# Performance work log

Measured on AMD Instinct MI355X. Metric: run time of the kernel, lower is better.

## Reference

```python
"""One layer of a bidirectional hybrid encoder with parallel head groups (Hymba-style).

A single pre-RMSNorm mixer sub-layer per layer. One combined input projection feeds two head groups:
  * group A: grouped-query softmax attention, 8 query heads / 2 kv heads, head_dim 128, per-head
    RMS-normalised q/k (QK-norm), 2-D axial rotary positions over a GRID_W-wide token grid,
    bidirectional, evaluated in 128-query blocks; output multiplied by a SiLU gate path.
  * group B: bidirectional mLSTM matrix memory, 4 heads (qk dim 128, v dim 256), exponential input
    gate, sigmoid forget gate, running-max stabiliser, chunkwise-parallel form; one scan per
    direction with separate gate parameters, directions summed, sigmoid output gate, per-head
    RMS norm, then a SiLU gate path.
Group outputs are concatenated and passed through one output projection back to the residual.

Inputs:  x_prompt (BATCH, SEQ, D_MODEL), x_sample (DEC_BATCH, DEC_SEQ, D_MODEL), weights stacked over DEPTH.
Outputs: (y_prompt (BATCH, SEQ, D_MODEL), y_sample (DEC_BATCH, DEC_SEQ, D_MODEL)).
"""
import math
import jax, jax.numpy as jnp
from jax import lax

D_MODEL = 2048
BATCH = 8
SEQ = 2048
DEPTH = 1
DEC_BATCH = 16
DEC_SEQ = 2048

D_MIX = 2048
ATTN_HEADS = 8
ATTN_KV_HEADS = 2
ATTN_HEAD_DIM = 128
ATTN_WIDTH = ATTN_HEADS * ATTN_HEAD_DIM
KV_WIDTH = ATTN_KV_HEADS * ATTN_HEAD_DIM
MLSTM_HEADS = 4
MLSTM_QK_DIM = 128
MLSTM_V_DIM = 256
MLSTM_QK_WIDTH = MLSTM_HEADS * MLSTM_QK_DIM
MLSTM_WIDTH = MLSTM_HEADS * MLSTM_V_DIM
N_GATE_COLS = 4 * MLSTM_HEADS
GRID_W = 64
ROPE_THETA = 10000.0
Q_BLOCK = 128
CHUNK = 128
EPS = 1e-6
IN_SPLITS = (ATTN_WIDTH, KV_WIDTH, KV_WIDTH, ATTN_WIDTH,
             MLSTM_QK_WIDTH, MLSTM_QK_WIDTH, MLSTM_WIDTH, MLSTM_WIDTH, MLSTM_WIDTH,
             N_GATE_COLS)
D_IN_PROJ = ATTN_WIDTH + 2 * KV_WIDTH + ATTN_WIDTH + 2 * MLSTM_QK_WIDTH + 3 * MLSTM_WIDTH + N_GATE_COLS


def rmsnorm(x, g):
    xf = x.astype(jnp.float32)
    y = xf * lax.rsqrt(jnp.mean(xf * xf, axis=-1, keepdims=True) + EPS) * g.astype(jnp.float32)
    return y.astype(x.dtype)


def axial_rope_tables(S):
    rows = S // GRID_W
    row = jnp.repeat(jnp.arange(rows), GRID_W).astype(jnp.float32)
    col = jnp.tile(jnp.arange(GRID_W), rows).astype(jnp.float32)
    nf = ATTN_HEAD_DIM // 4
    inv = 1.0 / (ROPE_THETA ** (jnp.arange(nf, dtype=jnp.float32) / nf))
    ang_r = row[:, None] * inv
    ang_c = col[:, None] * inv
    ang = jnp.concatenate([ang_r, ang_r, ang_c, ang_c], axis=-1)
    return jnp.cos(ang), jnp.sin(ang)


def apply_axial_rope(x, cos, sin):
    q = ATTN_HEAD_DIM // 4
    x1, x2, x3, x4 = x[..., :q], x[..., q:2 * q], x[..., 2 * q:3 * q], x[..., 3 * q:]
    rot = jnp.concatenate([-x2, x1, -x4, x3], axis=-1)
    return x * cos[None, :, None, :] + rot * sin[None, :, None, :]


def blocked_gqa_attention(q, k, v):
    B, S, H, D = q.shape
    G = H // ATTN_KV_HEADS
    nblk = S // Q_BLOCK
    scale = 1.0 / math.sqrt(D)
    qb = q.reshape(B, nblk, Q_BLOCK, ATTN_KV_HEADS, G, D).transpose(1, 0, 2, 3, 4, 5)

    def one_block(qi):
        s = jnp.einsum('bqkgd,bskd->bkgqs', qi, k) * scale
        p = jax.nn.softmax(s, axis=-1)
        return jnp.einsum('bkgqs,bskd->bqkgd', p, v)

    o = lax.map(one_block, qb)
    return o.transpose(1, 0, 2, 3, 4, 5).reshape(B, S, H * D)


def mlstm_chunkwise(q, k, v, i_pre, logf):
    B, H, S, dk = q.shape
    dv = v.shape[-1]
    nc = S // CHUNK

    def to_chunks(a):
        return jnp.moveaxis(a.reshape(a.shape[:2] + (nc, CHUNK) + a.shape[3:]), 2, 0)

    qc, kc, vc, ic, fc = (to_chunks(a) for a in (q, k, v, i_pre, logf))
    mask = jnp.tril(jnp.ones((CHUNK, CHUNK), dtype=bool))

    def step(carry, inp):
        C, n, m = carry
        qq, kk, vv, ii, ff = inp
        b = jnp.cumsum(ff, axis=-1)
        g = b[..., -1]
        a = b[..., :, None] - b[..., None, :] + ii[..., None, :]
        a = jnp.where(mask, a, -jnp.inf)
        inter = b + m[..., None]
        m_t = jnp.maximum(inter, jnp.max(a, axis=-1))
        w = jnp.exp(a - m_t[..., None])
        si = jnp.exp(inter - m_t)
        qk = jnp.einsum('bhtd,bhsd->bhts', qq, kk) * w
        num = jnp.einsum('bhts,bhsv->bhtv', qk, vv) + si[..., None] * jnp.einsum('bhtd,bhdv->bhtv', qq, C)
        den = jnp.sum(qk, axis=-1) + si * jnp.einsum('bhtd,bhd->bht', qq, n)
        h = num / jnp.maximum(jnp.abs(den), jnp.exp(-m_t))[..., None]
        e = g[..., None] - b + ii
        m_new = jnp.maximum(g + m, jnp.max(e, axis=-1))
        sc = jnp.exp(g + m - m_new)
        we = jnp.exp(e - m_new[..., None])
        C_new = sc[..., None, None] * C + jnp.einsum('bhs,bhsd,bhsv->bhdv', we, kk, vv)
        n_new = sc[..., None] * n + jnp.einsum('bhs,bhsd->bhd', we, kk)
        return (C_new, n_new, m_new), h

    init = (jnp.zeros((B, H, dk, dv), jnp.float32), jnp.zeros((B, H, dk), jnp.float32),
            jnp.zeros((B, H), jnp.float32))
    _, hs = lax.scan(step, init, (qc, kc, vc, ic, fc))
    return jnp.moveaxis(hs, 0, 2).reshape(B, H, S, dv)


def hybrid_layer(x, norm_g, w_in, b_gates, q_norm_g, k_norm_g, mlstm_norm_g, w_out):
    B, S, _ = x.shape
    f32 = jnp.float32
    h = rmsnorm(x, norm_g)
    proj = h @ w_in
    parts = []
    off = 0
    for size in IN_SPLITS:
        parts.append(proj[..., off:off + size])
        off += size
    aq, ak, av, az, mq, mk, mv, mo, mz, gates = parts

    cos, sin = axial_rope_tables(S)
    aq = rmsnorm(aq.reshape(B, S, ATTN_HEADS, ATTN_HEAD_DIM), q_norm_g).astype(f32)
    ak = rmsnorm(ak.reshape(B, S, ATTN_KV_HEADS, ATTN_HEAD_DIM), k_norm_g).astype(f32)
    av = av.reshape(B, S, ATTN_KV_HEADS, ATTN_HEAD_DIM).astype(f32)
    aq = apply_axial_rope(aq, cos, sin)
    ak = apply_axial_rope(ak, cos, sin)
    attn_out = blocked_gqa_attention(aq, ak, av).astype(x.dtype) * jax.nn.silu(az)

    g4 = (gates.astype(f32) + b_gates.astype(f32)).reshape(B, S, 4, MLSTM_HEADS)
    g4 = jnp.transpose(g4, (2, 0, 3, 1))
    i_f, f_f, i_b, f_b = g4[0], g4[1], g4[2], g4[3]
    mq = mq.astype(f32).reshape(B, S, MLSTM_HEADS, MLSTM_QK_DIM).transpose(0, 2, 1, 3) * (MLSTM_QK_DIM ** -0.5)
    mk = mk.astype(f32).reshape(B, S, MLSTM_HEADS, MLSTM_QK_DIM).transpose(0, 2, 1, 3)
    mv = mv.astype(f32).reshape(B, S, MLSTM_HEADS, MLSTM_V_DIM).transpose(0, 2, 1, 3)
    h_fwd = mlstm_chunkwise(mq, mk, mv, i_f, jax.nn.log_sigmoid(f_f))
    fl = lambda a: jnp.flip(a, axis=2)
    h_bwd = fl(mlstm_chunkwise(fl(mq), fl(mk), fl(mv), fl(i_b), fl(jax.nn.log_sigmoid(f_b))))
    hm = (h_fwd + h_bwd).transpose(0, 2, 1, 3)
    hm = jax.nn.sigmoid(mo.astype(f32)).reshape(B, S, MLSTM_HEADS, MLSTM_V_DIM) * hm
    hm = rmsnorm(hm, mlstm_norm_g.reshape(MLSTM_HEADS, MLSTM_V_DIM))
    mlstm_out = hm.reshape(B, S, MLSTM_WIDTH).astype(x.dtype) * jax.nn.silu(mz)

    y = jnp.concatenate([attn_out, mlstm_out], axis=-1) @ w_out
    return x + y.astype(x.dtype)


def trunk(x, norm_g, w_in, b_gates, q_norm_g, k_norm_g, mlstm_norm_g, w_out):
    for l in range(DEPTH):
        x = hybrid_layer(x, norm_g[l], w_in[l], b_gates[l], q_norm_g[l], k_norm_g[l],
                         mlstm_norm_g[l], w_out[l])
    return x


def setup_inputs(seed: int = 0) -> dict:
    key = jax.random.key(seed)
    ks = jax.random.split(key, 9)
    x_prompt = jax.random.normal(ks[0], (BATCH, SEQ, D_MODEL), jnp.float32)
    x_sample = jax.random.normal(ks[1], (DEC_BATCH, DEC_SEQ, D_MODEL), jnp.float32)
    norm_g = 1.0 + 0.02 * jax.random.normal(ks[2], (DEPTH, D_MODEL), jnp.float32)
    w_in = jax.random.normal(ks[3], (DEPTH, D_MODEL, D_IN_PROJ), jnp.float32) * (D_MODEL ** -0.5)
    fb = jnp.linspace(3.0, 6.0, MLSTM_HEADS, dtype=jnp.float32)
    zb = jnp.zeros((MLSTM_HEADS,), jnp.float32)
    gate_base = jnp.concatenate([zb, fb, zb, fb])
    b_gates = gate_base[None, :] + 0.1 * jax.random.normal(ks[4], (DEPTH, N_GATE_COLS), jnp.float32)
    q_norm_g = 1.0 + 0.02 * jax.random.normal(ks[5], (DEPTH, ATTN_HEAD_DIM), jnp.float32)
    k_norm_g = 1.0 + 0.02 * jax.random.normal(ks[6], (DEPTH, ATTN_HEAD_DIM), jnp.float32)
    mlstm_norm_g = 1.0 + 0.02 * jax.random.normal(ks[7], (DEPTH, MLSTM_WIDTH), jnp.float32)
    w_out = jax.random.normal(ks[8], (DEPTH, D_MIX, D_MODEL), jnp.float32) * (D_MIX ** -0.5)
    return {"x_prompt": x_prompt, "x_sample": x_sample, "norm_g": norm_g, "w_in": w_in,
            "b_gates": b_gates, "q_norm_g": q_norm_g, "k_norm_g": k_norm_g,
            "mlstm_norm_g": mlstm_norm_g, "w_out": w_out}


def reference(x_prompt, x_sample, norm_g, w_in, b_gates, q_norm_g, k_norm_g, mlstm_norm_g, w_out):
    y_prompt = trunk(x_prompt, norm_g, w_in, b_gates, q_norm_g, k_norm_g, mlstm_norm_g, w_out)
    y_sample = trunk(x_sample, norm_g, w_in, b_gates, q_norm_g, k_norm_g, mlstm_norm_g, w_out)
    return (y_prompt, y_sample)
```

## Files before the change

kernel.hip:

```cpp
#include <hip/hip_runtime.h>
#include <hip/hip_bf16.h>
#include <hip/hip_cooperative_groups.h>
#include <cstdio>
#include <cstdint>
#include <cmath>
namespace cg = cooperative_groups;

#ifndef HY_SEPARATE_ROPE
#define HY_SEPARATE_ROPE 0
#endif
#ifndef HY_SCHED_J
#define HY_SCHED_J 1
#endif
#ifndef HY_MLSTM_REF
#define HY_MLSTM_REF 0
#endif
#ifndef HY_N_LAUNCHES
#define HY_N_LAUNCHES 1
#endif

constexpr int SEQ = 2048, NSEQ = 24, NTOK = NSEQ * SEQ, TOK_PROMPT = 8 * SEQ, DM = 2048;
constexpr int NPROJ = 6672, NP256 = 6656;
constexpr float EPS = 1e-6f;

constexpr size_t MiB = 1u << 20;
constexpr size_t WS_CTL = 0, CTL_ZERO_BYTES = 1 * MiB;
constexpr int CW_BAR = 4096, CW_QUEUE = 8192;
constexpr size_t WS_ROPE = 1 * MiB;
constexpr size_t WS_W8T = 2 * MiB;
constexpr size_t WS_W1B = 14 * MiB;
constexpr size_t WS_WGT = 18 * MiB;
constexpr size_t WS_SW = 19 * MiB;
constexpr size_t WS_SA = 20 * MiB;
constexpr size_t WS_W2T = 30 * MiB;
constexpr size_t WS_GATES = 38 * MiB;
constexpr size_t WS_H = 42 * MiB;
constexpr size_t WS_HF = WS_H, WS_HB = WS_H + 96 * MiB;
constexpr size_t WS_MIX = 234 * MiB;
constexpr size_t DO_H8 = 0, DO_Q = 96 * MiB;
constexpr float A8_SCALE = 256.f, W8_SCALE = 512.f;
constexpr size_t WS_AK = 426 * MiB, WS_AV = 450 * MiB;
constexpr size_t WS_AZ = 474 * MiB;
constexpr size_t WS_MQ = 570 * MiB, WS_MK = 618 * MiB;
constexpr size_t WS_MV = 666 * MiB, WS_MO = 762 * MiB, WS_MZ = 858 * MiB;
constexpr size_t WS_END = 954 * MiB;

typedef unsigned short bf16;
__device__ __forceinline__ unsigned f2bf(float f) { unsigned u = __builtin_bit_cast(unsigned, f); return (u + 0x7fffu + ((u >> 16) & 1u)) >> 16; }
__device__ __forceinline__ unsigned pk2(float lo, float hi) { return f2bf(lo) | (f2bf(hi) << 16); }
__device__ __forceinline__ float bf2f(unsigned short b) { return __builtin_bit_cast(float, (unsigned)b << 16); }
__device__ __forceinline__ float bflo(unsigned w) { return __builtin_bit_cast(float, w << 16); }
__device__ __forceinline__ float bfhi(unsigned w) { return __builtin_bit_cast(float, w & 0xffff0000u); }
constexpr int NQA = 2560, NB0 = 2560, NB1 = 3584, NQ8 = 5632;
__device__ __forceinline__ unsigned pk4f8(float a, float b, float c, float d) {
    a = __builtin_fminf(__builtin_fmaxf(a, -448.f), 448.f); b = __builtin_fminf(__builtin_fmaxf(b, -448.f), 448.f); c = __builtin_fminf(__builtin_fmaxf(c, -448.f), 448.f); d = __builtin_fminf(__builtin_fmaxf(d, -448.f), 448.f);
    int w = 0; w = __builtin_amdgcn_cvt_pk_fp8_f32(a, b, w, false); w = __builtin_amdgcn_cvt_pk_fp8_f32(c, d, w, true); return (unsigned)w; }
__device__ __forceinline__ float log_sigmoid_f(float x) { return x >= 0.f ? -log1pf(expf(-x)) : x - log1pf(expf(x)); }
namespace pg8 {
#define PG8_LAS __attribute__((address_space(3)))
typedef unsigned short bf16_t;
typedef short bf16x8 __attribute__((ext_vector_type(8)));
typedef float f32x4 __attribute__((ext_vector_type(4)));
typedef unsigned u32x4 __attribute__((ext_vector_type(4)));
typedef int i32x4 __attribute__((ext_vector_type(4)));
constexpr int F8_TILES = 8;
constexpr int BM = 256, BK = 64, HALF = 128, HTB = HALF * BK * 2  , STAGE_BYTES = 8 * HTB, NXCD = 8, WGM = 8;

__host__ __device__ __forceinline__ int lds_byte(int r, int c) { const int st = (r >> 4) * 2 + (c >> 5), rr = r & 15, cc = c & 31, ob = rr * 64 + cc * 2; return st * 1024 + (ob ^ (((ob >> 9) & 1) << 5)); }
__host__ __device__ __forceinline__ void stage_rc(int b, int& R, int& C) { const int st = b / 1024, sb = b % 1024, swz = sb ^ (((sb >> 9) & 1) << 5); R = (st >> 1) * 16 + swz / 64; C = (st & 1) * 32 + (swz % 64) / 2; }
__host__ __device__ __forceinline__ int perm32(int rho) { const int n = rho >> 4, i = rho & 15; return 8 * (i >> 2) + 4 * n + (i & 3); }

struct Unit { int pm, pn; };
// ... 23 lines not shown
    PG8_LAS float* scl; const float* SA; const float* SW;
    __device__ __forceinline__ void prefetch(const Unit& u, int ui, int wid, int lane) const {
        const float* src = (wid < 4) ? SA + (size_t)u.pm * BM + wid * 64 + lane : SW + u.pn * BM + (wid - 4) * 64 + lane;
        __builtin_amdgcn_global_load_lds((const unsigned*)src, (PG8_LAS unsigned*)(scl + (ui & 1) * 512 + wid * 64), 4, 0, 0); }
    __device__ __forceinline__ void operator()(const f32x4 (&acc)[2][2][4][2], const Unit& u, int wr, int wc, int fr, int fq, int par = 0) const {
        const int pn = (MODE == 2) ? (u.pn < 10 ? u.pn : u.pn + 4) : u.pn + PN0; const int row0 = u.pm * BM + wr * 64 + fr;
        constexpr float SC = (MODE == 1) ? (1.f / 4096.f) : 1.f;
        float sa[2][4]; f32x4 sw[2][2];
        if constexpr (MODE == 2) { PG8_LAS float* T = scl + par * 512;
#pragma unroll
            for (int ai = 0; ai < 2; ++ai)
#pragma unroll
                for (int m = 0; m < 4; ++m) sa[ai][m] = T[ai * HALF + wr * 64 + m * 16 + fr];
#pragma unroll
            for (int bj = 0; bj < 2; ++bj)
#pragma unroll
                for (int n = 0; n < 2; ++n) sw[bj][n] = *(const PG8_LAS f32x4*)(T + 256 + bj * HALF + wc * 32 + 8 * fq + 4 * n); }
        auto val = [&](int ai, int bj, int m, int n) -> f32x4 {
            if constexpr (MODE == 2) { const i32x4 iv = __builtin_bit_cast(i32x4, acc[ai][bj][m][n]); const f32x4 f = {(float)iv[0], (float)iv[1], (float)iv[2], (float)iv[3]}; return f * sa[ai][m] * sw[bj][n]; }
            else return acc[ai][bj][m][n] * SC; };
        if (!HY_SEPARATE_ROPE && PN0 <= 4 && pn <= 4) {
            PG8_LAS float* gsrc = qkgL + ((pn < 4) ? 0 : 128); const int cb = 64 * (wc >> 1) + 16 * (wc & 1) + 4 * fq;
            const f32x4 g1 = *(const PG8_LAS f32x4*)(gsrc + cb), g2 = *(const PG8_LAS f32x4*)(gsrc + cb + 32);
#pragma unroll
            for (int ai = 0; ai < 2; ++ai)
#pragma unroll
                for (int m = 0; m < 4; ++m)
#pragma unroll
                    for (int bj = 0; bj < 2; ++bj) { const f32x4 a = val(ai, bj, m, 0), b = val(ai, bj, m, 1);
                        float s = ((a[0] * a[0] + a[1] * a[1]) + (a[2] * a[2] + a[3] * a[3])) + ((b[0] * b[0] + b[1] * b[1]) + (b[2] * b[2] + b[3] * b[3]));
                        s += __shfl_xor(s, 16); s += __shfl_xor(s, 32);
                        if (fq == 0) xch[((ai * HALF + wr * 64 + m * 16 + fr) * 2 + bj) * 4 + wc] = s; }
            asm volatile("s_waitcnt lgkmcnt(0)" ::: "memory"); __builtin_amdgcn_s_barrier(); asm volatile("" ::: "memory");
            bf16_t* base = (bf16_t*)(pn < 4 ? qb : ws + WS_AK); const int ldc = (pn < 4) ? 1024 : 256; const int colt = (pn < 4) ? pn * 256 : 0;
            PG8_LAS float* R = ropeL; const int j0 = 16 * (wc & 1) + 4 * fq;
#pragma unroll
            for (int ai = 0; ai < 2; ++ai)
#pragma unroll
                for (int m = 0; m < 4; ++m) { const int row = row0 + ai * HALF + m * 16; const int tl = row & (SEQ - 1); const int pos = (wc < 2) ? (tl >> 6) : (tl & 63);
                    const f32x4 cs0 = *(const PG8_LAS f32x4*)(R + (pos * 32 + j0) * 2), cs1 = *(const PG8_LAS f32x4*)(R + (pos * 32 + j0) * 2 + 4);
#pragma unroll
                    for (int bj = 0; bj < 2; ++bj) { const f32x4 pt = *(const PG8_LAS f32x4*)(xch + ((ai * HALF + wr * 64 + m * 16 + fr) * 2 + bj) * 4);
                        const float rstd = 1.f / sqrtf(((pt[0] + pt[1]) + (pt[2] + pt[3])) * (1.f / 128.f) + EPS);
                        const f32x4 y1 = val(ai, bj, m, 0) * rstd * g1, y2 = val(ai, bj, m, 1) * rstd * g2;
                        const float o10 = y1[0] * cs0[0] - y2[0] * cs0[1], o11 = y1[1] * cs0[2] - y2[1] * cs0[3], o12 = y1[2] * cs1[0] - y2[2] * cs1[1], o13 = y1[3] * cs1[2] - y2[3] * cs1[3];
                        const float o20 = y2[0] * cs0[0] + y1[0] * cs0[1], o21 = y2[1] * cs0[2] + y1[1] * cs0[3], o22 = y2[2] * cs1[0] + y1[2] * cs1[1], o23 = y2[3] * cs1[2] + y1[3] * cs1[3];
                        bf16_t* dst = base + (size_t)row * ldc + colt + bj * HALF + cb;
                        typedef unsigned u32x2v __attribute__((ext_vector_type(2)));
                        u32x2v w1, w2; w1.x = cvt_pk_bf16(o10, o11); w1.y = cvt_pk_bf16(o12, o13); w2.x = cvt_pk_bf16(o20, o21); w2.y = cvt_pk_bf16(o22, o23);
                        *(u32x2v*)dst = w1; *(u32x2v*)(dst + 32) = w2; } }
            return;
        }
        size_t off; int ldc, colt;
        if (pn < 4)       { off = 0; ldc = 1024; colt = pn * 256; }
        else if (pn == 4) { off = WS_AK;  ldc = 256;  colt = 0; }
        else if (pn == 5) { off = WS_AV;  ldc = 256;  colt = 0; }
        else if (pn < 10) { off = WS_AZ;  ldc = 1024; colt = (pn - 6) * 256; }
        else if (pn < 12) { off = WS_MQ;  ldc = 512;  colt = (pn - 10) * 256; }
        else if (pn < 14) { off = WS_MK;  ldc = 512;  colt = (pn - 12) * 256; }
        else if (pn < 18) { off = WS_MV;  ldc = 1024; colt = (pn - 14) * 256; }
        else if (pn < 22) { off = WS_MO;  ldc = 1024; colt = (pn - 18) * 256; }
        else              { off = WS_MZ;  ldc = 1024; colt = (pn - 22) * 256; }
        bf16_t* base = (bf16_t*)(pn < 4 ? qb : ws + off);
        const int col0 = colt + wc * 32 + 8 * fq;
#pragma unroll
        for (int ai = 0; ai < 2; ++ai)
#pragma unroll
            for (int m = 0; m < 4; ++m) { bf16_t* rowp = base + (size_t)(row0 + ai * HALF + m * 16) * ldc + col0;
#pragma unroll
                for (int bj = 0; bj < 2; ++bj) { const f32x4 v0 = val(ai, bj, m, 0), v1 = val(ai, bj, m, 1);
                    u32x4 w; w.x = cvt_pk_bf16(v0[0], v0[1]); w.y = cvt_pk_bf16(v0[2], v0[3]); w.z = cvt_pk_bf16(v1[0], v1[1]); w.w = cvt_pk_bf16(v1[2], v1[3]);
                    *(u32x4*)(rowp + bj * HALF) = w; } }
    }
};
struct EpiNull { static constexpr bool PERM = true, AFTER_DRAIN = false, PREFETCH = false; static constexpr int NSTORE = 0;
    __device__ __forceinline__ void operator()(const f32x4 (&acc)[2][2][4][2], const Unit& u, int wr, int wc, int fr, int fq) const {
#pragma unroll
        for (int ai = 0; ai < 2; ++ai)
#pragma unroll
            for (int bj = 0; bj < 2; ++bj)
#pragma unroll
                for (int m = 0; m < 4; ++m) asm volatile("" :: "v"(acc[ai][bj][m][0]), "v"(acc[ai][bj][m][1])); } };
struct EpiOut {
// ... 127 lines not shown
            for (int b = 0; b < 2; ++b)
#pragma unroll
                for (int m = 0; m < 4; ++m)
#pragma unroll
                    for (int n = 0; n < 2; ++n) { acc[a][b][m][n] = (f32x4){0.f, 0.f, 0.f, 0.f}; if constexpr (MODE != 0) asm volatile("" : "+v"(acc[a][b][m][n])); }
        cur = nxt; cA = nA; cB = nB; ++ui;
        if constexpr (ALIGN_EPI) { if (wr == 1) PG8_BAR; }
    }
    PG8_WAIT_V(0);
    if constexpr (!ALIGN_EPI) { if (wr == 0) PG8_BAR; }
    PG8_BAR;
    if constexpr (Epi::AFTER_DRAIN) { E.fused(acc, cur, wr, wc, fr, fq, lds, wid, lane); S.done(cur); }
#undef PG8_SA
#undef PG8_SB
#undef PG8_STAGE
#undef PG8_LDA
#undef PG8_LDB
#undef PG8_MMA
#undef PG8_MMAW_F8
#undef PG8_MMAW_BF
#undef PG8_MMA_F8
#undef PG8_MMA_I8
#undef PG8_MMA_BF
#undef PG8_CAT8
#undef PG8_WAIT_V
#undef PG8_WAIT_L
#undef PG8_BAR
#undef PG8_SCHED
}
}
namespace attn {
using bf16 = __hip_bfloat16;
constexpr int   D = 128, NW = 8, QBLK = 32, KVBLK = 64;
constexpr float SCALE = 0.088388347648318440f;
constexpr float THR = 8.f;
constexpr int SDEPTH = 2;
constexpr int LDQ = 1024, LDK = 256, LDO = 4096, LDZ = 1024;
constexpr size_t SHM_V = KVBLK * D * 2, SHM_K = KVBLK * D * 2, SHM_ATTN = 2 * SHM_V + 2 * SHM_K + NW * 64 * 4;
using bf16x8 = __attribute__((ext_vector_type(8))) short;
using s16x4  = __attribute__((ext_vector_type(4))) short;
using f32x16 = __attribute__((ext_vector_type(16))) float;
using f32x8  = __attribute__((ext_vector_type(8))) float;
using u32x4  = __attribute__((ext_vector_type(4))) unsigned;
#define KSWZ(row, colB) ((row) * 256 + ((colB) ^ (((row) & 7) << 4)))
#define SBAR() __builtin_amdgcn_sched_barrier(0)
__device__ __forceinline__ int crow(int r, int hi) { return (r & 3) + 8 * (r >> 2) + 4 * hi; }
__device__ __forceinline__ unsigned cvtpk(float lo, float hi) {
  unsigned r; asm volatile("v_cvt_pk_bf16_f32 %0, %1, %2" : "=v"(r) : "v"(lo), "v"(hi)); return r;
}
template <typename TIn> struct Stage;
template <> struct Stage<bf16>  { using T = bf16x8;
  __device__ static __forceinline__ T ld8(const bf16* p) { return *reinterpret_cast<const bf16x8*>(p); }
  __device__ static __forceinline__ bf16x8 tobf(T x) { return x; } };
template <> struct Stage<float> { using T = f32x8;
  __device__ static __forceinline__ T ld8(const float* p) { return *reinterpret_cast<const f32x8*>(p); }
  __device__ static __forceinline__ bf16x8 tobf(T x) {
    u32x4 w = {cvtpk(x[0], x[1]), cvtpk(x[2], x[3]), cvtpk(x[4], x[5]), cvtpk(x[6], x[7])}; return *reinterpret_cast<bf16x8*>(&w); } };

__device__ __forceinline__ void partialSM(f32x16& p0, f32x16& p1, float& m_reg, float& mn, float& alpha) {
  constexpr float C = SCALE * 1.4426950408889634f;
  float pmax = p0[0]; for (int r = 1; r < 16; ++r) pmax = fmaxf(pmax, p0[r]); for (int r = 0; r < 16; ++r) pmax = fmaxf(pmax, p1[r]);
  { auto rr = __builtin_amdgcn_permlane32_swap(__float_as_uint(pmax), __float_as_uint(pmax), false, false);
    pmax = fmaxf(__uint_as_float(rr[0]), __uint_as_float(rr[1])); }
  if (__builtin_expect(__all(pmax - m_reg <= THR / SCALE), 1)) { mn = m_reg; alpha = 1.f; }
  else { mn = fmaxf(m_reg, pmax); alpha = __builtin_amdgcn_exp2f((m_reg - mn) * C); m_reg = mn; }
  float mnC = -mn * C;
  for (int r = 0; r < 16; ++r) p0[r] = fmaf(p0[r], C, mnC); for (int r = 0; r < 16; ++r) p1[r] = fmaf(p1[r], C, mnC);
  for (int r = 0; r < 16; ++r) p0[r] = __builtin_amdgcn_exp2f(p0[r]);
}
__device__ __forceinline__ void finishSM(f32x16& p0, f32x16& p1, float alpha, float& l_reg, bf16x8& pa0, bf16x8& pa1, bf16x8& pa2, bf16x8& pa3) {
  for (int r = 0; r < 16; ++r) p1[r] = __builtin_amdgcn_exp2f(p1[r]);
  float ps = 0; for (int r = 0; r < 16; ++r) ps += p0[r]; for (int r = 0; r < 16; ++r) ps += p1[r];
  { auto rr = __builtin_amdgcn_permlane32_swap(__float_as_uint(ps), __float_as_uint(ps), false, false);
    ps = __uint_as_float(rr[0]) + __uint_as_float(rr[1]); }
  l_reg = l_reg * alpha + ps;
#define PK4(P, BASE, OUT) do { unsigned a0 = cvtpk(P[BASE + 0], P[BASE + 1]), a1 = cvtpk(P[BASE + 2], P[BASE + 3]);   \
    unsigned b0 = cvtpk(P[BASE + 4], P[BASE + 5]), b1 = cvtpk(P[BASE + 6], P[BASE + 7]);                              \
    auto r0 = __builtin_amdgcn_permlane32_swap(a0, b0, false, false); auto r1 = __builtin_amdgcn_permlane32_swap(a1, b1, false, false); \
    u32x4 w = {r0[0], r1[0], r0[1], r1[1]}; OUT = *reinterpret_cast<bf16x8*>(&w); } while (0)
  PK4(p0, 0, pa0); PK4(p0, 8, pa1); PK4(p1, 0, pa2); PK4(p1, 8, pa3);
#undef PK4
}
__device__ __forceinline__ void qkt(f32x16& p0, f32x16& p1, const bf16* Ks, const bf16x8* qr, int r32, int hi) {
  p0 = f32x16{}; p1 = f32x16{};
  for (int d0 = 0; d0 < 8; ++d0) { int cb = (d0 * 16 + hi * 8) * 2;
    bf16x8 b0 = *reinterpret_cast<const bf16x8*>((const char*)Ks + KSWZ(r32, cb));
    bf16x8 b1 = *reinterpret_cast<const bf16x8*>((const char*)Ks + KSWZ(32 + r32, cb));
    p0 = __builtin_amdgcn_mfma_f32_32x32x16_bf16(b0, qr[d0], p0, 0, 0, 0);
    p1 = __builtin_amdgcn_mfma_f32_32x32x16_bf16(b1, qr[d0], p1, 0, 0, 0); }
}
__device__ __forceinline__ int v_st(int k, int c) { const int kk = (k & ~0xC) | ((k & 4) << 1) | ((k & 8) >> 1); return ((kk >> 3) * 4 + (c >> 5)) * 512 + ((kk & 7) * 32 + (c & 31)) * 2; }
__device__ __forceinline__ int v_rd_base(int lane) { return ((lane & 3) << 3) | (((lane >> 2) & 3) << 6) | (((lane >> 4) & 1) << 5) | (((lane >> 5) & 1) << 8); }
constexpr int v_rd_off(int d0, int ks, int half) { return d0 * 512 + ks * 4096 + half * 2048; }
template <int OFF> __device__ __forceinline__ s16x4 tr_read(int vb) {
  s16x4 r; asm volatile("ds_read_b64_tr_b16 %0, %1 offset:%2" : "=&v"(r) : "v"(vb), "i"(OFF) : "memory"); return r;
}
template <int D0> __device__ __forceinline__ void pv_one(f32x16& od, int vb, bf16x8 pa0, bf16x8 pa1, bf16x8 pa2, bf16x8 pa3) {
  const s16x4 l0 = tr_read<v_rd_off(D0, 0, 0)>(vb), h0 = tr_read<v_rd_off(D0, 0, 1)>(vb), l1 = tr_read<v_rd_off(D0, 1, 0)>(vb), h1 = tr_read<v_rd_off(D0, 1, 1)>(vb);
  const s16x4 l2 = tr_read<v_rd_off(D0, 2, 0)>(vb), h2 = tr_read<v_rd_off(D0, 2, 1)>(vb), l3 = tr_read<v_rd_off(D0, 3, 0)>(vb), h3 = tr_read<v_rd_off(D0, 3, 1)>(vb);
  asm volatile("s_waitcnt lgkmcnt(0)" ::: "memory"); SBAR();
#define PK(L, H) (bf16x8){L[0], L[1], L[2], L[3], H[0], H[1], H[2], H[3]}
  od = __builtin_amdgcn_mfma_f32_32x32x16_bf16(pa0, PK(l0, h0), od, 0, 0, 0);
  od = __builtin_amdgcn_mfma_f32_32x32x16_bf16(pa1, PK(l1, h1), od, 0, 0, 0);
  od = __builtin_amdgcn_mfma_f32_32x32x16_bf16(pa2, PK(l2, h2), od, 0, 0, 0);
  od = __builtin_amdgcn_mfma_f32_32x32x16_bf16(pa3, PK(l3, h3), od, 0, 0, 0);
#undef PK
}
__device__ __forceinline__ void pv_d0(f32x16* o, int vb, bf16x8 pa0, bf16x8 pa1, bf16x8 pa2, bf16x8 pa3) {
  pv_one<0>(o[0], vb, pa0, pa1, pa2, pa3); pv_one<1>(o[1], vb, pa0, pa1, pa2, pa3); pv_one<2>(o[2], vb, pa0, pa1, pa2, pa3); pv_one<3>(o[3], vb, pa0, pa1, pa2, pa3);
}

template <typename TQ>
__device__ __forceinline__ void attn_dense_body(const TQ* Qb, const bf16* __restrict__ Kh, const bf16* __restrict__ Vh,
                                                unsigned char* Ob, const unsigned short* __restrict__ Zb, int seq, char* lds) {
  using St = Stage<bf16>; using SQ = Stage<TQ>;
  int tid = threadIdx.x; asm volatile("" : "+v"(tid));
  const int wid = tid >> 6, lane = tid & 63, r32 = lane & 31, hi = lane >> 5;
  bf16* V_lds = (bf16*)lds; bf16* K_lds = (bf16*)(lds + 2 * SHM_V);
  float* ws = (float*)(lds + 2 * SHM_V + 2 * SHM_K) + wid * 64; float* li_l = ws; float* al_l = ws + 32;
  float m_reg = -1e30f, l_reg = 0; f32x16 o[4] = {}; bf16x8 qr[8];
  const TQ* Qw = Qb + (long)(wid * QBLK + r32) * LDQ + hi * 8;
#pragma unroll
  for (int d0 = 0; d0 < 8; ++d0) qr[d0] = SQ::tobf(SQ::ld8(Qw + d0 * 16));
  const int sr = tid >> 4, sc = (tid & 15) * 8, vst0 = v_st(sr, sc), vst1 = v_st(32 + sr, sc);
  const int vb0 = (int)(uintptr_t)V_lds + v_rd_base(lane);
  struct { typename St::T vs0, vs1, ks0, ks1; } sr_[SDEPTH];
#define SLOAD(i, k0) do { sr_[i].vs0 = St::ld8(&Vh[(long)((k0) + sr) * LDK + sc]); sr_[i].vs1 = St::ld8(&Vh[(long)((k0) + 32 + sr) * LDK + sc]); \
    sr_[i].ks0 = St::ld8(&Kh[(long)((k0) + sr) * LDK + sc]); sr_[i].ks1 = St::ld8(&Kh[(long)((k0) + 32 + sr) * LDK + sc]); } while (0)
#define SWRITE(b, i) do { *(bf16x8*)((char*)V_lds + (b) * SHM_V + vst0) = St::tobf(sr_[i].vs0);          \
    *(bf16x8*)((char*)V_lds + (b) * SHM_V + vst1) = St::tobf(sr_[i].vs1); int kc = sc * 2;               \
    *(bf16x8*)((char*)K_lds + (b) * SHM_K + KSWZ(sr, kc)) = St::tobf(sr_[i].ks0);                       \
    *(bf16x8*)((char*)K_lds + (b) * SHM_K + KSWZ(32 + sr, kc)) = St::tobf(sr_[i].ks1); } while (0)
#define SWAIT() do { if constexpr (SDEPTH == 2) asm volatile("s_waitcnt vmcnt(4)" ::: "memory"); else asm volatile("s_waitcnt vmcnt(0)" ::: "memory"); } while (0)
#define RESC(a) do { if (__any((a) < 1.f)) { if (hi == 0) al_l[r32] = (a); asm volatile("s_waitcnt lgkmcnt(0)" ::: "memory"); \
    for (int d = 0; d < 4; ++d) for (int r = 0; r < 16; ++r) o[d][r] *= al_l[crow(r, hi)]; } } while (0)
  f32x16 pA0, pA1, pB0, pB1; float mnA, mnB, alA, alB; bf16x8 pa0, pa1, pa2, pa3; const int NT = seq / KVBLK;
  constexpr int SE = 0, SO = SDEPTH - 1;
  SLOAD(SE, 0); asm volatile("s_waitcnt vmcnt(0)" ::: "memory"); SWRITE(0, SE); __syncthreads();
  qkt(pA0, pA1, K_lds, qr, r32, hi); partialSM(pA0, pA1, m_reg, mnA, alA);
  SLOAD(SO, KVBLK); if constexpr (SDEPTH == 2) { if (2 < NT) SLOAD(SE, 2 * KVBLK); }
  SWAIT(); SWRITE(1, SO); __syncthreads();
  for (int j = 1; j + 1 < NT; j += 2) {
    SBAR(); qkt(pB0, pB1, (bf16*)((char*)K_lds + SHM_K), qr, r32, hi);
    finishSM(pA0, pA1, alA, l_reg, pa0, pa1, pa2, pa3); SBAR();
    SLOAD(SO, (j + SDEPTH) * KVBLK); SBAR();
    pv_d0(o, vb0, pa0, pa1, pa2, pa3); partialSM(pB0, pB1, m_reg, mnB, alB);
    __syncthreads(); SWAIT(); SWRITE(0, SE);
    RESC(alB); __syncthreads();
    SBAR(); qkt(pA0, pA1, K_lds, qr, r32, hi);
    finishSM(pB0, pB1, alB, l_reg, pa0, pa1, pa2, pa3); SBAR();
    if (SDEPTH == 1 || j + 3 < NT) SLOAD(SE, (j + 1 + SDEPTH) * KVBLK); SBAR();
    pv_d0(o, vb0 + (int)SHM_V, pa0, pa1, pa2, pa3); partialSM(pA0, pA1, m_reg, mnA, alA);
    __syncthreads(); SWAIT(); SWRITE(1, SO);
    RESC(alA); __syncthreads();
  }
  SBAR(); qkt(pB0, pB1, (bf16*)((char*)K_lds + SHM_K), qr, r32, hi);
  finishSM(pA0, pA1, alA, l_reg, pa0, pa1, pa2, pa3); SBAR();
  pv_d0(o, vb0, pa0, pa1, pa2, pa3); partialSM(pB0, pB1, m_reg, mnB, alB);
  __syncthreads(); RESC(alB);
  finishSM(pB0, pB1, alB, l_reg, pa0, pa1, pa2, pa3); SBAR();
  pv_d0(o, vb0 + (int)SHM_V, pa0, pa1, pa2, pa3);
  if (hi == 0) li_l[r32] = l_reg; asm volatile("s_waitcnt lgkmcnt(0)" ::: "memory");
  float rli[16];
#pragma unroll
  for (int r = 0; r < 16; ++r) rli[r] = __builtin_amdgcn_rcpf(li_l[crow(r, hi)]);
  __syncthreads();
  { unsigned short* stg = (unsigned short*)(lds + wid * 8192);
#pragma unroll
    for (int r = 0; r < 16; ++r) { const int orow = crow(r, hi);
#pragma unroll
      for (int d0 = 0; d0 < 4; ++d0) { unsigned u = __builtin_bit_cast(unsigned, o[d0][r] * rli[r]); u = (u + 0x7fffu + ((u >> 16) & 1u)) >> 16; stg[orow * 128 + d0 * 32 + r32] = (unsigned short)u; } }
    asm volatile("s_waitcnt lgkmcnt(0)" ::: "memory");
    unsigned char* Ow = Ob + (long)(wid * QBLK) * LDO; const unsigned short* Zw = Zb + (long)(wid * QBLK) * LDZ;
#pragma unroll 2
    for (int i = 0; i < 8; ++i) { const int row = i * 4 + (lane >> 4), ch = lane & 15;
      const u32x4 ov = *(const u32x4*)(stg + row * 128 + ch * 8); const u32x4 zv = *(const u32x4*)(Zw + (long)row * LDZ + ch * 8); float g8[8];
#pragma unroll
      for (int e = 0; e < 4; ++e) { const float z0 = __builtin_bit_cast(float, zv[e] << 16), z1 = __builtin_bit_cast(float, zv[e] & 0xffff0000u);
        g8[2 * e] = __builtin_bit_cast(float, ov[e] << 16) * (z0 * __builtin_amdgcn_rcpf(1.f + __expf(-z0))) * A8_SCALE; g8[2 * e + 1] = __builtin_bit_cast(float, ov[e] & 0xffff0000u) * (z1 * __builtin_amdgcn_rcpf(1.f + __expf(-z1))) * A8_SCALE; }
      typedef unsigned u32x2o __attribute__((ext_vector_type(2)));
      u32x2o w; w.x = pk4f8(g8[0], g8[1], g8[2], g8[3]); w.y = pk4f8(g8[4], g8[5], g8[6], g8[7]);
      *(u32x2o*)(Ow + (long)row * LDO + ch * 8) = w; } }
#undef SLOAD
#undef SWRITE
#undef SWAIT
#undef RESC
}

}
// ... 634 lines not shown
#define BOTH(k) (IN(k) && IN((k) + 1))
#ifndef HY_DUP_MASK
#define HY_DUP_MASK 0
#endif
#ifndef HY_PROBE_NULL
#define HY_PROBE_NULL 0
#endif
#ifndef HY_ML_PROBE_MODE
#define HY_ML_PROBE_MODE 0
#endif
#define DUP(k) (((HY_DUP_MASK) >> (k)) & 1)
#define GRID_BAR_CG() do { cg::this_grid().sync(); } while (0)
#define GRID_BAR() do { if (!xposted) { xbar = xcd_barrier_post(ctl + CW_BAR, bst); xposted = true; } xcd_barrier(xbar); } while (0)

    if (IN(0) && DUP(0)) { p0_prologue(args, lds, vcu, G, tid, wave, lane); __syncthreads(); }
    if (IN(0)) { p0_prologue(args, lds, vcu, G, tid, wave, lane); if (BOTH(0)) GRID_BAR(); }

    if (IN(1)) {
        { const float* Rg = (const float*)(ws + WS_ROPE); LAS float* Rl = (LAS float*)(lds + ROPE_LDS_OFF); LAS float* Gl = (LAS float*)(lds + QKG_LDS_OFF);
          for (int e = tid; e < 64 * 32 * 2; e += NWAVES * 64) Rl[e] = Rg[e];
          if (tid < 128) { Gl[tid] = args.in[5][tid]; Gl[128 + tid] = args.in[6][tid]; }
          __syncthreads(); }
        { pg8::Gemm g{(const pg8::bf16_t*)((unsigned char*)args.out + DO_H8), (const pg8::bf16_t*)(ws + WS_W8T), NTOK, NQ8, DM / 2, DM / 128}; pg8::StaticOrder S; S.init(NTOK, NQ8, G, bx);
          pg8::EpiProjT<0, 2> E{ws, (PG8_LAS float*)(lds + XCH_OFF), (PG8_LAS float*)(lds + ROPE_LDS_OFF), (PG8_LAS float*)(lds + QKG_LDS_OFF), (unsigned char*)args.out + DO_Q, (PG8_LAS float*)(lds + SCL_LDS_OFF), (const float*)(ws + WS_SA), (const float*)(ws + WS_SW)};
          pg8::gemm_phase<pg8::EpiProjT<0, 2>, pg8::StaticOrder, true, true, 2>(lds, g, S, E); }
        { pg8::Gemm g{(const pg8::bf16_t*)(ws + WS_H), (const pg8::bf16_t*)(ws + WS_W1B), NTOK, NB1 - NB0, DM, DM / 64}; pg8::StaticOrder S; S.init(NTOK, NB1 - NB0, G, bx);
          pg8::EpiProjT<NB0 / 256, 0> E{ws, (PG8_LAS float*)(lds + XCH_OFF), (PG8_LAS float*)(lds + ROPE_LDS_OFF), (PG8_LAS float*)(lds + QKG_LDS_OFF), (unsigned char*)args.out + DO_Q, nullptr, nullptr, nullptr};
          pg8::gemm_phase<pg8::EpiProjT<NB0 / 256, 0>, pg8::StaticOrder, true, true, 0>(lds, g, S, E); }
        { const int nun = (NTOK / 256) * (NQ8 / 256), full = nun / G, rem = nun - full * G, light = G - rem;
          if (bx >= rem) for (int it = (bx - rem) * NWAVES + wave; it < NTOK / 48; it += light * NWAVES) gate_rows48(ws, args.in[4], it * 48, lane); }
        if (BOTH(1)) GRID_BAR();
    }

#if HY_SEPARATE_ROPE
    if (IN(2)) { p2_qknorm_rope(args, vcu, G, wave, lane); if (BOTH(2)) GRID_BAR(); }
#endif

#define ATTN_UNIT(grp_, w_) do { const int b_ = (grp_) >> 1, kvh_ = (grp_) & 1, h_ = kvh_ * 4 + ((w_) >> 3), qb_ = (w_) & 7; const size_t row0_ = (size_t)b_ * SEQ + qb_ * 256; \
        const bf16* Q_ = (const bf16*)((unsigned char*)args.out + DO_Q) + row0_ * 1024 + h_ * 128; unsigned char* O_ = ws + WS_MIX + row0_ * 4096 + h_ * 128; const attn::bf16* K_ = (const attn::bf16*)(ws + WS_AK) + (size_t)b_ * SEQ * 256 + kvh_ * 128; \
        const attn::bf16* V_ = (const attn::bf16*)(ws + WS_AV) + (size_t)b_ * SEQ * 256 + kvh_ * 128; const bf16* Z_ = (const bf16*)(ws + WS_AZ) + row0_ * 1024 + h_ * 128; \
        int seqv_ = SEQ; asm volatile("" : "+s"(seqv_)); attn::attn_dense_body<attn::bf16>((const attn::bf16*)Q_, K_, V_, O_, Z_, seqv_, (char*)lds_raw); __syncthreads(); } while (0)
#if HY_SCHED_J
    const bool schedJ = one_launch && G == 256;
    if (schedJ) {
        const int xl = vcu >> 5, s = vcu & 31;
        if (s < 24) ml::mlstm_item<0>(ws, lds, xl * 24 + s, tid);
        else for (int j = 0; j < 2; ++j) ATTN_UNIT(xl, 2 * (s - 24) + j);
        GRID_BAR();
        const int n_rest = (s < 16) ? 6 : 5, n_p5 = (s < 16) ? 8 : 16, p5_0 = (s < 16) ? 8 * (xl * 16 + s) : 1024 + 16 * (xl * 16 + (s - 16));
        int p5_done = 0;
        for (int jr = 0; jr < n_rest; ++jr) {
            if ((jr & 1) == 0) { const int tgt = (n_p5 * ((jr >> 1) + 1)) / 3;
                p5_batch(args, lds, p5_0 + p5_done, tgt - p5_done); p5_done = tgt; }
            const int li = s + 32 * jr;
            const int grp = (li < 16) ? xl : xl + 8 * (1 + ((li - 16) >> 5)), w = (li < 16) ? 16 + li : (li - 16) & 31;
            ATTN_UNIT(grp, w);
        }
        GRID_BAR();
    }
#else
    const bool schedJ = false;
#endif

    if (!schedJ && IN(3)) {
        for (int u = vcu; u < NSEQ * 2 * 32; u += G) ATTN_UNIT(u >> 5, u & 31);
        if (BOTH(3)) GRID_BAR();
    }

    if (!schedJ && IN(4) && DUP(4)) {
#if HY_MLSTM_REF
        p4_mlstm_recurrent(args, lds, vcu, G, tid);
#else
        for (int item = vcu; item < NSEQ * 8; item += G) ml::mlstm_item<HY_ML_PROBE_MODE>(ws, lds, item, tid);
#endif
// ... 55 lines not shown
```

Measured before the change: 1.958 ms.

## Store QK-normed rotary q/k as fp8 and run QK^T with fp8 MFMA

The fused in-projection epilogue now writes the normalised, rotated q and k as scaled fp8 instead of bf16. The attention body loads them with fp8 layouts and swizzles and computes scores with the 32x32x64 f8f6f4 MFMA, folding the scale back into the softmax factor. This halves q/k traffic and LDS footprint and cuts QK^T MFMA issue count. In exchange it lowers score precision, adds hand-written asm with fixed nops, and drops support for the separate RoPE path.

```diff
diff --git a/kernel.hip b/kernel.hip
--- a/kernel.hip
+++ b/kernel.hip
@@ -38,6 +38,7 @@
 constexpr size_t WS_HF = WS_H, WS_HB = WS_H + 96 * MiB;
 constexpr size_t WS_MIX = 234 * MiB;
 constexpr size_t DO_H8 = 0, DO_Q = 96 * MiB;
+constexpr float QK8_SCALE = 16.f;
 constexpr float A8_SCALE = 256.f, W8_SCALE = 512.f;
 constexpr size_t WS_AK = 426 * MiB, WS_AV = 450 * MiB;
 constexpr size_t WS_AZ = 474 * MiB;
@@ -127,7 +128,7 @@
                         s += __shfl_xor(s, 16); s += __shfl_xor(s, 32);
                         if (fq == 0) xch[((ai * HALF + wr * 64 + m * 16 + fr) * 2 + bj) * 4 + wc] = s; }
             asm volatile("s_waitcnt lgkmcnt(0)" ::: "memory"); __builtin_amdgcn_s_barrier(); asm volatile("" ::: "memory");
-            bf16_t* base = (bf16_t*)(pn < 4 ? qb : ws + WS_AK); const int ldc = (pn < 4) ? 1024 : 256; const int colt = (pn < 4) ? pn * 256 : 0;
+            unsigned char* base = pn < 4 ? qb : ws + WS_AK; const int ldc = (pn < 4) ? 1024 : 256; const int colt = (pn < 4) ? pn * 256 : 0;
             PG8_LAS float* R = ropeL; const int j0 = 16 * (wc & 1) + 4 * fq;
 #pragma unroll
             for (int ai = 0; ai < 2; ++ai)
@@ -140,10 +141,8 @@
                         const f32x4 y1 = val(ai, bj, m, 0) * rstd * g1, y2 = val(ai, bj, m, 1) * rstd * g2;
                         const float o10 = y1[0] * cs0[0] - y2[0] * cs0[1], o11 = y1[1] * cs0[2] - y2[1] * cs0[3], o12 = y1[2] * cs1[0] - y2[2] * cs1[1], o13 = y1[3] * cs1[2] - y2[3] * cs1[3];
                         const float o20 = y2[0] * cs0[0] + y1[0] * cs0[1], o21 = y2[1] * cs0[2] + y1[1] * cs0[3], o22 = y2[2] * cs1[0] + y1[2] * cs1[1], o23 = y2[3] * cs1[2] + y1[3] * cs1[3];
-                        bf16_t* dst = base + (size_t)row * ldc + colt + bj * HALF + cb;
-                        typedef unsigned u32x2v __attribute__((ext_vector_type(2)));
-                        u32x2v w1, w2; w1.x = cvt_pk_bf16(o10, o11); w1.y = cvt_pk_bf16(o12, o13); w2.x = cvt_pk_bf16(o20, o21); w2.y = cvt_pk_bf16(o22, o23);
-                        *(u32x2v*)dst = w1; *(u32x2v*)(dst + 32) = w2; } }
+                        unsigned char* dst = base + (size_t)row * ldc + colt + bj * HALF + cb;
+                        *(unsigned*)dst = pk4f8(o10 * QK8_SCALE, o11 * QK8_SCALE, o12 * QK8_SCALE, o13 * QK8_SCALE); *(unsigned*)(dst + 32) = pk4f8(o20 * QK8_SCALE, o21 * QK8_SCALE, o22 * QK8_SCALE, o23 * QK8_SCALE); } }
             return;
         }
         size_t off; int ldc, colt;
@@ -337,17 +336,19 @@
 namespace attn {
 using bf16 = __hip_bfloat16;
 constexpr int   D = 128, NW = 8, QBLK = 32, KVBLK = 64;
-constexpr float SCALE = 0.088388347648318440f;
+constexpr float SCALE = 0.088388347648318440f / (QK8_SCALE * QK8_SCALE);
 constexpr float THR = 8.f;
 constexpr int SDEPTH = 2;
 constexpr int LDQ = 1024, LDK = 256, LDO = 4096, LDZ = 1024;
-constexpr size_t SHM_V = KVBLK * D * 2, SHM_K = KVBLK * D * 2, SHM_ATTN = 2 * SHM_V + 2 * SHM_K + NW * 64 * 4;
+constexpr size_t SHM_V = KVBLK * D * 2, SHM_K = KVBLK * D, SHM_ATTN = 65536 + NW * 64 * 4;
 using bf16x8 = __attribute__((ext_vector_type(8))) short;
 using s16x4  = __attribute__((ext_vector_type(4))) short;
 using f32x16 = __attribute__((ext_vector_type(16))) float;
 using f32x8  = __attribute__((ext_vector_type(8))) float;
 using u32x4  = __attribute__((ext_vector_type(4))) unsigned;
-#define KSWZ(row, colB) ((row) * 256 + ((colB) ^ (((row) & 7) << 4)))
+#define KSWZ(row, colB) ((row) * 128 + ((colB) ^ ((((row) >> 1) & 7) << 4)))
+typedef int i32x8 __attribute__((ext_vector_type(8)));
+typedef int i32x4a __attribute__((ext_vector_type(4)));
 #define SBAR() __builtin_amdgcn_sched_barrier(0)
 __device__ __forceinline__ int crow(int r, int hi) { return (r & 3) + 8 * (r >> 2) + 4 * hi; }
 __device__ __forceinline__ unsigned cvtpk(float lo, float hi) {
@@ -386,13 +387,17 @@
   PK4(p0, 0, pa0); PK4(p0, 8, pa1); PK4(p1, 0, pa2); PK4(p1, 8, pa3);
 #undef PK4
 }
-__device__ __forceinline__ void qkt(f32x16& p0, f32x16& p1, const bf16* Ks, const bf16x8* qr, int r32, int hi) {
-  p0 = f32x16{}; p1 = f32x16{};
-  for (int d0 = 0; d0 < 8; ++d0) { int cb = (d0 * 16 + hi * 8) * 2;
-    bf16x8 b0 = *reinterpret_cast<const bf16x8*>((const char*)Ks + KSWZ(r32, cb));
-    bf16x8 b1 = *reinterpret_cast<const bf16x8*>((const char*)Ks + KSWZ(32 + r32, cb));
-    p0 = __builtin_amdgcn_mfma_f32_32x32x16_bf16(b0, qr[d0], p0, 0, 0, 0);
-    p1 = __builtin_amdgcn_mfma_f32_32x32x16_bf16(b1, qr[d0], p1, 0, 0, 0); }
+__device__ __forceinline__ void qkt(f32x16& p0, f32x16& p1, const unsigned char* Ks, const i32x8* qf, int r32, int hi) {
+  i32x8 ka[2], kb[2];
+#pragma unroll
+  for (int s = 0; s < 2; ++s) { const int cb = 64 * s + 32 * hi;
+    const i32x4a a0 = *reinterpret_cast<const i32x4a*>(Ks + KSWZ(r32, cb)), a1 = *reinterpret_cast<const i32x4a*>(Ks + KSWZ(r32, cb + 16));
+    const i32x4a b0 = *reinterpret_cast<const i32x4a*>(Ks + KSWZ(32 + r32, cb)), b1 = *reinterpret_cast<const i32x4a*>(Ks + KSWZ(32 + r32, cb + 16));
+    ka[s] = __builtin_shufflevector(a0, a1, 0, 1, 2, 3, 4, 5, 6, 7); kb[s] = __builtin_shufflevector(b0, b1, 0, 1, 2, 3, 4, 5, 6, 7); }
+  asm volatile("v_mfma_f32_32x32x64_f8f6f4 %0, %1, %2, 0" : "=&v"(p0) : "v"(ka[0]), "v"(qf[0]));
+  asm volatile("v_mfma_f32_32x32x64_f8f6f4 %0, %1, %2, 0" : "=&v"(p1) : "v"(kb[0]), "v"(qf[0]));
+  asm volatile("v_mfma_f32_32x32x64_f8f6f4 %0, %1, %2, %0" : "+v"(p0) : "v"(ka[1]), "v"(qf[1]));
+  asm volatile("v_mfma_f32_32x32x64_f8f6f4 %0, %1, %2, %0\n\ts_nop 15\n\ts_nop 7" : "+v"(p1) : "v"(kb[1]), "v"(qf[1]));
 }
 __device__ __forceinline__ int v_st(int k, int c) { const int kk = (k & ~0xC) | ((k & 4) << 1) | ((k & 8) >> 1); return ((kk >> 3) * 4 + (c >> 5)) * 512 + ((kk & 7) * 32 + (c & 31)) * 2; }
 __device__ __forceinline__ int v_rd_base(int lane) { return ((lane & 3) << 3) | (((lane >> 2) & 3) << 6) | (((lane >> 4) & 1) << 5) | (((lane >> 5) & 1) << 8); }
@@ -416,27 +421,27 @@
 }
 
 template <typename TQ>
-__device__ __forceinline__ void attn_dense_body(const TQ* Qb, const bf16* __restrict__ Kh, const bf16* __restrict__ Vh,
+__device__ __forceinline__ void attn_dense_body(const unsigned char* __restrict__ Qb, const unsigned char* __restrict__ Kh, const bf16* __restrict__ Vh,
                                                 unsigned char* Ob, const unsigned short* __restrict__ Zb, int seq, char* lds) {
   using St = Stage<bf16>; using SQ = Stage<TQ>;
   int tid = threadIdx.x; asm volatile("" : "+v"(tid));
   const int wid = tid >> 6, lane = tid & 63, r32 = lane & 31, hi = lane >> 5;
-  bf16* V_lds = (bf16*)lds; bf16* K_lds = (bf16*)(lds + 2 * SHM_V);
-  float* ws = (float*)(lds + 2 * SHM_V + 2 * SHM_K) + wid * 64; float* li_l = ws; float* al_l = ws + 32;
-  float m_reg = -1e30f, l_reg = 0; f32x16 o[4] = {}; bf16x8 qr[8];
-  const TQ* Qw = Qb + (long)(wid * QBLK + r32) * LDQ + hi * 8;
-#pragma unroll
-  for (int d0 = 0; d0 < 8; ++d0) qr[d0] = SQ::tobf(SQ::ld8(Qw + d0 * 16));
+  bf16* V_lds = (bf16*)lds; unsigned char* K_lds = (unsigned char*)(lds + 2 * SHM_V);
+  float* ws = (float*)(lds + 65536) + wid * 64; float* li_l = ws; float* al_l = ws + 32;
+  float m_reg = -1e30f, l_reg = 0; f32x16 o[4] = {}; i32x8 qr[2];
+  const unsigned char* Qw = Qb + (long)(wid * QBLK + r32) * LDQ + hi * 32;
+#pragma unroll
+  for (int s2 = 0; s2 < 2; ++s2) { const i32x4a lo = *reinterpret_cast<const i32x4a*>(Qw + 64 * s2), hi4 = *reinterpret_cast<const i32x4a*>(Qw + 64 * s2 + 16); qr[s2] = __builtin_shufflevector(lo, hi4, 0, 1, 2, 3, 4, 5, 6, 7); }
   const int sr = tid >> 4, sc = (tid & 15) * 8, vst0 = v_st(sr, sc), vst1 = v_st(32 + sr, sc);
+  const int kr = tid >> 3, kc = (tid & 7) * 16, kst = KSWZ(kr, kc);
   const int vb0 = (int)(uintptr_t)V_lds + v_rd_base(lane);
-  struct { typename St::T vs0, vs1, ks0, ks1; } sr_[SDEPTH];
+  struct { typename St::T vs0, vs1; i32x4a ks; } sr_[SDEPTH];
 #define SLOAD(i, k0) do { sr_[i].vs0 = St::ld8(&Vh[(long)((k0) + sr) * LDK + sc]); sr_[i].vs1 = St::ld8(&Vh[(long)((k0) + 32 + sr) * LDK + sc]); \
-    sr_[i].ks0 = St::ld8(&Kh[(long)((k0) + sr) * LDK + sc]); sr_[i].ks1 = St::ld8(&Kh[(long)((k0) + 32 + sr) * LDK + sc]); } while (0)
+    sr_[i].ks = *reinterpret_cast<const i32x4a*>(Kh + (long)((k0) + kr) * LDK + kc); } while (0)
 #define SWRITE(b, i) do { *(bf16x8*)((char*)V_lds + (b) * SHM_V + vst0) = St::tobf(sr_[i].vs0);          \
-    *(bf16x8*)((char*)V_lds + (b) * SHM_V + vst1) = St::tobf(sr_[i].vs1); int kc = sc * 2;               \
-    *(bf16x8*)((char*)K_lds + (b) * SHM_K + KSWZ(sr, kc)) = St::tobf(sr_[i].ks0);                       \
-    *(bf16x8*)((char*)K_lds + (b) * SHM_K + KSWZ(32 + sr, kc)) = St::tobf(sr_[i].ks1); } while (0)
-#define SWAIT() do { if constexpr (SDEPTH == 2) asm volatile("s_waitcnt vmcnt(4)" ::: "memory"); else asm volatile("s_waitcnt vmcnt(0)" ::: "memory"); } while (0)
+    *(bf16x8*)((char*)V_lds + (b) * SHM_V + vst1) = St::tobf(sr_[i].vs1);                                \
+    *(i32x4a*)(K_lds + (b) * SHM_K + kst) = sr_[i].ks; } while (0)
+#define SWAIT() do { if constexpr (SDEPTH == 2) asm volatile("s_waitcnt vmcnt(3)" ::: "memory"); else asm volatile("s_waitcnt vmcnt(0)" ::: "memory"); } while (0)
 #define RESC(a) do { if (__any((a) < 1.f)) { if (hi == 0) al_l[r32] = (a); asm volatile("s_waitcnt lgkmcnt(0)" ::: "memory"); \
     for (int d = 0; d < 4; ++d) for (int r = 0; r < 16; ++r) o[d][r] *= al_l[crow(r, hi)]; } } while (0)
   f32x16 pA0, pA1, pB0, pB1; float mnA, mnB, alA, alB; bf16x8 pa0, pa1, pa2, pa3; const int NT = seq / KVBLK;
@@ -446,7 +451,7 @@
   SLOAD(SO, KVBLK); if constexpr (SDEPTH == 2) { if (2 < NT) SLOAD(SE, 2 * KVBLK); }
   SWAIT(); SWRITE(1, SO); __syncthreads();
   for (int j = 1; j + 1 < NT; j += 2) {
-    SBAR(); qkt(pB0, pB1, (bf16*)((char*)K_lds + SHM_K), qr, r32, hi);
+    SBAR(); qkt(pB0, pB1, K_lds + SHM_K, qr, r32, hi);
     finishSM(pA0, pA1, alA, l_reg, pa0, pa1, pa2, pa3); SBAR();
     SLOAD(SO, (j + SDEPTH) * KVBLK); SBAR();
     pv_d0(o, vb0, pa0, pa1, pa2, pa3); partialSM(pB0, pB1, m_reg, mnB, alB);
@@ -459,7 +464,7 @@
     __syncthreads(); SWAIT(); SWRITE(1, SO);
     RESC(alA); __syncthreads();
   }
-  SBAR(); qkt(pB0, pB1, (bf16*)((char*)K_lds + SHM_K), qr, r32, hi);
+  SBAR(); qkt(pB0, pB1, K_lds + SHM_K, qr, r32, hi);
   finishSM(pA0, pA1, alA, l_reg, pa0, pa1, pa2, pa3); SBAR();
   pv_d0(o, vb0, pa0, pa1, pa2, pa3); partialSM(pB0, pB1, m_reg, mnB, alB);
   __syncthreads(); RESC(alB);
@@ -1160,14 +1165,15 @@
         if (BOTH(1)) GRID_BAR();
     }
 
+static_assert(!HY_SEPARATE_ROPE, "the attention body takes fp8 q / k rows, which only the fused in-projection epilogue writes");
 #if HY_SEPARATE_ROPE
     if (IN(2)) { p2_qknorm_rope(args, vcu, G, wave, lane); if (BOTH(2)) GRID_BAR(); }
 #endif
 
 #define ATTN_UNIT(grp_, w_) do { const int b_ = (grp_) >> 1, kvh_ = (grp_) & 1, h_ = kvh_ * 4 + ((w_) >> 3), qb_ = (w_) & 7; const size_t row0_ = (size_t)b_ * SEQ + qb_ * 256; \
-        const bf16* Q_ = (const bf16*)((unsigned char*)args.out + DO_Q) + row0_ * 1024 + h_ * 128; unsigned char* O_ = ws + WS_MIX + row0_ * 4096 + h_ * 128; const attn::bf16* K_ = (const attn::bf16*)(ws + WS_AK) + (size_t)b_ * SEQ * 256 + kvh_ * 128; \
+        const unsigned char* Q_ = (const unsigned char*)args.out + DO_Q + row0_ * 1024 + h_ * 128; unsigned char* O_ = ws + WS_MIX + row0_ * 4096 + h_ * 128; const unsigned char* K_ = ws + WS_AK + (size_t)b_ * SEQ * 256 + kvh_ * 128; \
         const attn::bf16* V_ = (const attn::bf16*)(ws + WS_AV) + (size_t)b_ * SEQ * 256 + kvh_ * 128; const bf16* Z_ = (const bf16*)(ws + WS_AZ) + row0_ * 1024 + h_ * 128; \
-        int seqv_ = SEQ; asm volatile("" : "+s"(seqv_)); attn::attn_dense_body<attn::bf16>((const attn::bf16*)Q_, K_, V_, O_, Z_, seqv_, (char*)lds_raw); __syncthreads(); } while (0)
+        int seqv_ = SEQ; asm volatile("" : "+s"(seqv_)); attn::attn_dense_body<attn::bf16>(Q_, K_, V_, O_, Z_, seqv_, (char*)lds_raw); __syncthreads(); } while (0)
 #if HY_SCHED_J
     const bool schedJ = one_launch && G == 256;
     if (schedJ) {
```

Result: faster. 1.880 ms (-4.0%).
